# Optimization experiments

Hardware: AMD Instinct MI355X
Metric: run time of the kernel (lower is better)

The kernel has to match this reference:

```python
"""Hybrid post-norm decoder layer with two parallel token mixers (DEPTH layers).

Per layer i (residual stream h of shape (BATCH, SEQ, D_MODEL)):
  z = h @ w_in[i]  -> columns split into [qA | kA | vA | qB | kB | vB | gate_A | gate_B]
  mixer A: MoBA block-sparse causal attention (16 heads x 128, rotary, blocks of 256,
           per-query top-3 fully-past blocks by q . mean(k_block) + own block causal,
           selected blocks gathered)
  mixer B: sliding-window (128) grouped-query attention, 32 q heads / 4 kv heads x 64,
           rotary, learned per-head attention sinks, banded blocks of 128 queries
  merge:   m = sigmoid(gate_A) * (yA @ w_up_a) + sigmoid(gate_B) * (yB @ w_up_b); mix = m @ w_o
  h = LayerNorm1(alpha * h + mix)                       (DeepNorm post-norm)
  h = LayerNorm2(alpha * h + relu(h @ w_ff_up)^2 @ w_ff_down)
  h = h + sigmoid(h @ w_ple_gate) * (p[i] @ w_ple)       (per-layer input embedding)
Inputs: x (BATCH, SEQ, D_MODEL), p (DEPTH, BATCH, SEQ, 256), per-layer weights stacked on a
leading DEPTH axis. Output: (BATCH, SEQ, D_MODEL).
"""
import jax, jax.numpy as jnp
from jax import lax
import numpy as np

D_MODEL = 4096
BATCH = 4
SEQ = 2048
DEPTH = 1

A_HEAD_DIM = 128
A_WIDTH = D_MODEL // 2
A_HEADS = A_WIDTH // A_HEAD_DIM
MOBA_BLOCK = 256
MOBA_TOPK = 3
MOBA_Q_CHUNK = 16
B_HEAD_DIM = 64
B_WIDTH = D_MODEL // 2
B_Q_HEADS = B_WIDTH // B_HEAD_DIM
B_GROUP = 8
B_KV_HEADS = B_Q_HEADS // B_GROUP
B_KV_WIDTH = B_KV_HEADS * B_HEAD_DIM
WINDOW = 128
D_FF = 4 * D_MODEL
PLE_DIM = 256
ROPE_THETA = 10000.0
LN_EPS = 1e-5
DEEPNORM_ALPHA = (2.0 * DEPTH) ** 0.25
DEEPNORM_BETA = (8.0 * DEPTH) ** -0.25
IN_SIZES = (A_WIDTH, A_WIDTH, A_WIDTH, B_WIDTH, B_KV_WIDTH, B_KV_WIDTH, D_MODEL, D_MODEL)
IN_SPLITS = tuple(int(s) for s in np.cumsum(IN_SIZES)[:-1])
IN_TOTAL = int(sum(IN_SIZES))


def rope(x, pos):
    half = x.shape[-1] // 2
    inv_freq = ROPE_THETA ** (-jnp.arange(half, dtype=jnp.float32) / half)
    ang = pos.astype(jnp.float32)[:, None] * inv_freq[None, :]
    cos = jnp.cos(ang).astype(x.dtype)
    sin = jnp.sin(ang).astype(x.dtype)
    x1, x2 = x[..., :half], x[..., half:]
    return jnp.concatenate([x1 * cos - x2 * sin, x1 * sin + x2 * cos], axis=-1)


def layer_norm(x, g, b):
    xf = x.astype(jnp.float32)
    mu = jnp.mean(xf, axis=-1, keepdims=True)
    var = jnp.mean(jnp.square(xf - mu), axis=-1, keepdims=True)
    y = (xf - mu) * lax.rsqrt(var + LN_EPS) * g.astype(jnp.float32) + b.astype(jnp.float32)
    return y.astype(x.dtype)


def moba_attention(q, k, v):
    bsz, n_heads, seq, hd = q.shape
    n_blocks = -(-seq // MOBA_BLOCK)
    pad = n_blocks * MOBA_BLOCK - seq
    k_blocks = jnp.pad(k, ((0, 0), (0, 0), (0, pad), (0, 0))).reshape(bsz, n_heads, n_blocks, MOBA_BLOCK, hd)
    v_blocks = jnp.pad(v, ((0, 0), (0, 0), (0, pad), (0, 0))).reshape(bsz, n_heads, n_blocks, MOBA_BLOCK, hd)
    k_mean = jnp.mean(k_blocks.astype(jnp.float32), axis=3)
    top_k = min(MOBA_TOPK, max(n_blocks - 1, 1))
    scale = hd ** -0.5
    b_idx = jnp.arange(bsz)[:, None, None]
    h_idx = jnp.arange(n_heads)[None, :, None]
    blk_ids = jnp.arange(n_blocks)
    key_offsets = jnp.arange(MOBA_BLOCK)

    def attend_chunk(c):
        q0 = c * MOBA_Q_CHUNK
        qc = lax.dynamic_slice_in_dim(q, q0, MOBA_Q_CHUNK, axis=2)
        blk = q0 // MOBA_BLOCK
        q_pos = q0 + jnp.arange(MOBA_Q_CHUNK)
        gate = jnp.einsum('bhqd,bhnd->bhqn', qc.astype(jnp.float32), k_mean)
        gate = jnp.where(blk_ids < blk, gate, -jnp.inf)
        _, sel = lax.top_k(gate, top_k)
        valid = sel < blk
        flat = sel.reshape(bsz, n_heads, MOBA_Q_CHUNK * top_k)
        k_sel = k_blocks[b_idx, h_idx, flat].reshape(bsz, n_heads, MOBA_Q_CHUNK, top_k, MOBA_BLOCK, hd)
        v_sel = v_blocks[b_idx, h_idx, flat].reshape(bsz, n_heads, MOBA_Q_CHUNK, top_k, MOBA_BLOCK, hd)
        s_sel = jnp.einsum('bhqd,bhqkjd->bhqkj', qc, k_sel, preferred_element_type=jnp.float32) * scale
        s_sel = jnp.where(valid[..., None], s_sel, -jnp.inf)
        k_own = lax.dynamic_index_in_dim(k_blocks, blk, axis=2, keepdims=False)
        v_own = lax.dynamic_index_in_dim(v_blocks, blk, axis=2, keepdims=False)
        s_own = jnp.einsum('bhqd,bhjd->bhqj', qc, k_own, preferred_element_type=jnp.float32) * scale
        k_pos = blk * MOBA_BLOCK + key_offsets
        s_own = jnp.where(k_pos[None, :] <= q_pos[:, None], s_own, -jnp.inf)
        s = jnp.concatenate([s_sel.reshape(bsz, n_heads, MOBA_Q_CHUNK, top_k * MOBA_BLOCK), s_own], axis=-1)
        prob = jax.nn.softmax(s, axis=-1)
        p_sel = prob[..., :top_k * MOBA_BLOCK].reshape(bsz, n_heads, MOBA_Q_CHUNK, top_k, MOBA_BLOCK).astype(v.dtype)
        p_own = prob[..., top_k * MOBA_BLOCK:].astype(v.dtype)
        return (jnp.einsum('bhqkj,bhqkjd->bhqd', p_sel, v_sel)
                + jnp.einsum('bhqj,bhjd->bhqd', p_own, v_own))

    out = lax.map(attend_chunk, jnp.arange(seq // MOBA_Q_CHUNK))
    return out.transpose(1, 2, 0, 3, 4).reshape(bsz, n_heads, seq, hd)


def swa_sink_attention(q, k, v, sinks):
    bsz, n_kv, grp, seq, hd = q.shape
    n_qb = seq // WINDOW
    qb = q.reshape(bsz, n_kv, grp, n_qb, WINDOW, hd)

    def band(t):
        tp = jnp.pad(t, ((0, 0), (0, 0), (WINDOW, 0), (0, 0)))
        prev = tp[:, :, :seq].reshape(bsz, n_kv, n_qb, WINDOW, hd)
        cur = tp[:, :, WINDOW:].reshape(bsz, n_kv, n_qb, WINDOW, hd)
        return jnp.concatenate([prev, cur], axis=3)

    k_band, v_band = band(k), band(v)
    s = jnp.einsum('bkgnqd,bknjd->bkgnqj', qb, k_band, preferred_element_type=jnp.float32) * (hd ** -0.5)
    n = jnp.arange(n_qb)[:, None, None]
    q_abs = n * WINDOW + jnp.arange(WINDOW)[None, :, None]
    k_abs = n * WINDOW + jnp.arange(2 * WINDOW)[None, None, :] - WINDOW
    mask = (k_abs >= 0) & (k_abs <= q_abs) & (q_abs - k_abs < WINDOW)
    s = jnp.where(mask, s, -jnp.inf)
    sink_col = jnp.broadcast_to(sinks.astype(jnp.float32)[None, :, :, None, None, None], s.shape[:-1] + (1,))
    prob = jax.nn.softmax(jnp.concatenate([s, sink_col], axis=-1), axis=-1)[..., :-1]
    out = jnp.einsum('bkgnqj,bknjd->bkgnqd', prob.astype(v.dtype), v_band)
    return out.reshape(bsz, n_kv, grp, seq, hd)


def setup_inputs(seed: int = 0) -> dict:
    key = jax.random.key(seed)
    ks = jax.random.split(key, 16)
    f32 = jnp.float32
    nrm = lambda k, shape, s: jax.random.normal(k, shape, f32) * s
    col_scale = jnp.concatenate([
        jnp.ones((2 * A_WIDTH,), f32), jnp.full((A_WIDTH,), DEEPNORM_BETA, f32),
        jnp.ones((B_WIDTH + B_KV_WIDTH,), f32), jnp.full((B_KV_WIDTH,), DEEPNORM_BETA, f32),
        jnp.ones((2 * D_MODEL,), f32)])
    return {
        'x': nrm(ks[0], (BATCH, SEQ, D_MODEL), 1.0),
        'p': nrm(ks[1], (DEPTH, BATCH, SEQ, PLE_DIM), 1.0),
        'w_in': nrm(ks[2], (DEPTH, D_MODEL, IN_TOTAL), D_MODEL ** -0.5) * col_scale,
        'b_gate': nrm(ks[3], (DEPTH, 2, D_MODEL), 0.02),
        'sinks': nrm(ks[4], (DEPTH, B_Q_HEADS), 0.5),
        'w_up_a': nrm(ks[5], (DEPTH, A_WIDTH, D_MODEL), DEEPNORM_BETA * A_WIDTH ** -0.5),
        'w_up_b': nrm(ks[6], (DEPTH, B_WIDTH, D_MODEL), DEEPNORM_BETA * B_WIDTH ** -0.5),
        'w_o': nrm(ks[7], (DEPTH, D_MODEL, D_MODEL), DEEPNORM_BETA * D_MODEL ** -0.5),
        'ln1_g': 1.0 + nrm(ks[8], (DEPTH, D_MODEL), 0.02),
        'ln1_b': nrm(ks[9], (DEPTH, D_MODEL), 0.02),
        'w_ff_up': nrm(ks[10], (DEPTH, D_MODEL, D_FF), D_MODEL ** -0.5),
        'w_ff_down': nrm(ks[11], (DEPTH, D_FF, D_MODEL), DEEPNORM_BETA * D_FF ** -0.5),
        'ln2_g': 1.0 + nrm(ks[12], (DEPTH, D_MODEL), 0.02),
        'ln2_b': nrm(ks[13], (DEPTH, D_MODEL), 0.02),
        'w_ple': nrm(ks[14], (DEPTH, PLE_DIM, D_MODEL), PLE_DIM ** -0.5),
        'w_ple_gate': nrm(ks[15], (DEPTH, D_MODEL, D_MODEL), D_MODEL ** -0.5),
    }


def reference(x, p, w_in, b_gate, sinks, w_up_a, w_up_b, w_o, ln1_g, ln1_b,
              w_ff_up, w_ff_down, ln2_g, ln2_b, w_ple, w_ple_gate):
    bsz, seq, _ = x.shape
    pos = jnp.arange(seq)
    h = x
    for i in range(DEPTH):
        z = jnp.einsum('bsd,df->bsf', h, w_in[i])
        qa, ka, va, qb, kb, vb, ga, gb = jnp.split(z, IN_SPLITS, axis=-1)
        to_heads_a = lambda t: t.reshape(bsz, seq, A_HEADS, A_HEAD_DIM).transpose(0, 2, 1, 3)
        qa_h, ka_h, va_h = rope(to_heads_a(qa), pos), rope(to_heads_a(ka), pos), to_heads_a(va)
        ya = moba_attention(qa_h, ka_h, va_h).transpose(0, 2, 1, 3).reshape(bsz, seq, A_WIDTH)
        qb_h = rope(qb.reshape(bsz, seq, B_KV_HEADS, B_GROUP, B_HEAD_DIM).transpose(0, 2, 3, 1, 4), pos)
        to_heads_b = lambda t: t.reshape(bsz, seq, B_KV_HEADS, B_HEAD_DIM).transpose(0, 2, 1, 3)
        kb_h, vb_h = rope(to_heads_b(kb), pos), to_heads_b(vb)
        yb = swa_sink_attention(qb_h, kb_h, vb_h, sinks[i].reshape(B_KV_HEADS, B_GROUP))
        yb = yb.transpose(0, 3, 1, 2, 4).reshape(bsz, seq, B_WIDTH)
        gate_a = jax.nn.sigmoid(ga + b_gate[i, 0])
        gate_b = jax.nn.sigmoid(gb + b_gate[i, 1])
        merged = (gate_a * jnp.einsum('bsc,cd->bsd', ya, w_up_a[i])
                  + gate_b * jnp.einsum('bsc,cd->bsd', yb, w_up_b[i]))
        mix = jnp.einsum('bsd,de->bse', merged, w_o[i])
        h = layer_norm(DEEPNORM_ALPHA * h + mix, ln1_g[i], ln1_b[i])
        u = jnp.square(jax.nn.relu(jnp.einsum('bsd,df->bsf', h, w_ff_up[i])))
        ff = jnp.einsum('bsf,fd->bsd', u, w_ff_down[i])
        h = layer_norm(DEEPNORM_ALPHA * h + ff, ln2_g[i], ln2_b[i])
        ple = jnp.einsum('bsp,pd->bsd', p[i], w_ple[i])
        h = h + jax.nn.sigmoid(jnp.einsum('bsd,de->bse', h, w_ple_gate[i])) * ple
    return h
```

## Files before the change

### kernel.hip

```cpp
#include <hip/hip_runtime.h>
#include <cstdio>
#include <cstdint>
#include <cmath>
namespace pg8 {
#define PG8_LAS __attribute__((address_space(3)))
typedef unsigned short bf16_t;
typedef short bf16x8 __attribute__((ext_vector_type(8)));
typedef float f32x4 __attribute__((ext_vector_type(4)));
typedef unsigned u32x4 __attribute__((ext_vector_type(4)));
constexpr int BM = 256, BK = 64, HALF = 128, HTB = HALF * BK * 2  , STAGE_BYTES = 8 * HTB, NXCD = 8, WGM = 8;

__host__ __device__ __forceinline__ int lds_byte(int r, int c) { const int st = (r >> 4) * 2 + (c >> 5), rr = r & 15, cc = c & 31, ob = rr * 64 + cc * 2; return st * 1024 + (ob ^ (((ob >> 9) & 1) << 5)); }
__host__ __device__ __forceinline__ void stage_rc(int b, int& R, int& C) { const int st = b / 1024, sb = b % 1024, swz = sb ^ (((sb >> 9) & 1) << 5); R = (st >> 1) * 16 + swz / 64; C = (st & 1) * 32 + (swz % 64) / 2; }
__host__ __device__ __forceinline__ int perm32(int rho) { const int n = rho >> 4, i = rho & 15; return 8 * (i >> 2) + 4 * n + (i & 3); }

struct Unit { int pm, pn; };
struct Gemm { const bf16_t* A; const bf16_t* Bt; int M, N, K; float oscale; };
typedef int i32x8 __attribute__((ext_vector_type(8)));
typedef int i32x4v __attribute__((ext_vector_type(4)));
__device__ __forceinline__ i32x8 cat16(bf16x8 lo, bf16x8 hi) { const i32x4v a = __builtin_bit_cast(i32x4v, lo), b = __builtin_bit_cast(i32x4v, hi); return __builtin_shufflevector(a, b, 0, 1, 2, 3, 4, 5, 6, 7); }

struct StaticOrder {
    int nM, nN, nwg, G, c;
    __host__ __device__ void init(int M, int N, int G_, int c_) { nM = M / BM; nN = N / BM; nwg = nM * nN; G = G_; c = c_; }
// ... 13 lines not shown
    const f32x2 av = __builtin_elementwise_abs(v), d = av * 0.2316418882f + 1.0f;
    f32x2 t; t.x = __builtin_amdgcn_rcpf(d.x); t.y = __builtin_amdgcn_rcpf(d.y);
    f32x2 q = t * 0.5307027145f + (-0.7265760135f); q = q * t + 0.7107068705f; q = q * t + (-0.142248368f); q = q * t + 0.127414796f; q = q * t;
    const f32x2 s = (v * v) * (-0.72134752044f);
    f32x2 e; e.x = __builtin_amdgcn_exp2f(s.x); e.y = __builtin_amdgcn_exp2f(s.y);
    const f32x2 m = v * (q * e), r = v - m;
    f32x2 o; o.x = v.x < 0.f ? m.x : r.x; o.y = v.y < 0.f ? m.y : r.y; return o;
}

template <int ACT  > struct EpiBf16 {
    static constexpr bool PERM = true, AFTER_DRAIN = false; static_assert(ACT == 0 || ACT == 1, "EpiBf16: ACT is 0 (none) or 1 (gelu_pk)");
    bf16_t* O; int ldc; const float* bias; int split_cols; size_t split_stride; float scale0;
    __device__ __forceinline__ void operator()(const f32x4 (&acc)[2][2][4][2], const Unit& u, int wr, int wc, int fr, int fq) const {
        const int row0 = u.pm * BM + wr * 64 + fr; int colt = u.pn * BM; bf16_t* base = O;
        float sc = 1.f; if (split_cols) { const int t = colt / split_cols; base += (size_t)t * split_stride; colt -= t * split_cols; if (t == 0) sc = scale0; }
        const int col0 = colt + wc * 32 + 8 * fq, bcol0 = u.pn * BM + wc * 32 + 8 * fq;
        f32x4 bv[2][2];
#pragma unroll
        for (int bj = 0; bj < 2; ++bj)
#pragma unroll
            for (int n = 0; n < 2; ++n) bv[bj][n] = bias ? *(const f32x4*)(bias + bcol0 + bj * HALF + 4 * n) : (f32x4){0.f, 0.f, 0.f, 0.f};
#pragma unroll
        for (int ai = 0; ai < 2; ++ai)
#pragma unroll
            for (int m = 0; m < 4; ++m) { bf16_t* rowp = base + (size_t)(row0 + ai * HALF + m * 16) * ldc + col0;
#pragma unroll
                for (int bj = 0; bj < 2; ++bj) { f32x4 v0 = acc[ai][bj][m][0] + bv[bj][0], v1 = acc[ai][bj][m][1] + bv[bj][1];
                    if (ACT == 1) { f32x2 a = gelu_pk((f32x2){v0[0], v0[1]}), b = gelu_pk((f32x2){v0[2], v0[3]}), c = gelu_pk((f32x2){v1[0], v1[1]}), d = gelu_pk((f32x2){v1[2], v1[3]});
                        v0 = (f32x4){a.x, a.y, b.x, b.y}; v1 = (f32x4){c.x, c.y, d.x, d.y}; }
                    v0 = v0 * sc; v1 = v1 * sc; u32x4 w; w.x = cvt_pk_bf16(v0[0], v0[1]); w.y = cvt_pk_bf16(v0[2], v0[3]); w.z = cvt_pk_bf16(v1[0], v1[1]); w.w = cvt_pk_bf16(v1[2], v1[3]);
                    *(u32x4*)(rowp + bj * HALF) = w; } }
    }
};
template <class Epi, class Sched, bool ALIGN_EPI = false, bool SP2 = false, bool F8 = false>
__device__ __forceinline__ void gemm_phase(PG8_LAS unsigned char* lds, const Gemm g, const Sched& S, const Epi& E) {
    int tid_ = threadIdx.x; asm volatile("" : "+v"(tid_));
    const int tid = tid_, wid = __builtin_amdgcn_readfirstlane(tid >> 6), lane = tid & 63, wr = wid >> 2, wc = wid & 3, fr = lane & 15, fq = lane >> 4;
    const int K = g.K, nt = K / BK;
    unsigned voffA[2], voffB[2];
#pragma unroll
    for (int i = 0; i < 2; ++i) { int R, C; stage_rc(tid * 16 + i * 8192, R, C); const int Rb = Epi::PERM ? ((R & ~31) + perm32(R & 31)) : R;
        voffA[i] = (unsigned)(R * K + C) * 2u; voffB[i] = (unsigned)(Rb * K + C) * 2u; }
    const size_t kstep = (size_t)(BK * 2);
    const size_t hstep = (size_t)HALF * K * 2;
    const size_t tstep = 2 * hstep;
    const unsigned ldsw = (unsigned)wid * 1024u;
    const int aoff = lds_byte(wr * 64 + fr, fq * 8), boff = lds_byte(wc * 32 + fr, fq * 8);
#define PG8_SA(b, h) (((b) * 2 + (h)) * HTB)
#define PG8_SB(b, h) ((4 + (b) * 2 + (h)) * HTB)
#define PG8_STAGE(bufoff, gbase, voff) do { _Pragma("unroll") for (int _i = 0; _i < 2; ++_i) \
        __builtin_amdgcn_global_load_lds((const unsigned*)((const char*)(gbase) + (voff)[_i]), (PG8_LAS unsigned*)(lds + (bufoff) + ldsw + _i * 8192), 16, 0, 0); } while (0)
#define PG8_LDA(dst, b, h) do { _Pragma("unroll") for (int m = 0; m < 4; ++m) { if constexpr (F8) dst##8[m] = cat16(*(const PG8_LAS bf16x8*)(lds + PG8_SA(b, h) + aoff + m * 2048), *(const PG8_LAS bf16x8*)(lds + PG8_SA(b, h) + aoff + m * 2048 + 1024)); \
        else { _Pragma("unroll") for (int k = 0; k < 2; ++k) dst[m][k] = *(const PG8_LAS bf16x8*)(lds + PG8_SA(b, h) + aoff + m * 2048 + k * 1024); } } } while (0)
#define PG8_LDB(dst, b, h) do { _Pragma("unroll") for (int n = 0; n < 2; ++n) { if constexpr (F8) dst##8[n] = cat16(*(const PG8_LAS bf16x8*)(lds + PG8_SB(b, h) + boff + n * 2048), *(const PG8_LAS bf16x8*)(lds + PG8_SB(b, h) + boff + n * 2048 + 1024)); \
        else { _Pragma("unroll") for (int k = 0; k < 2; ++k) dst[n][k] = *(const PG8_LAS bf16x8*)(lds + PG8_SB(b, h) + boff + n * 2048 + k * 1024); } } } while (0)
#define PG8_MMA(ai, bj, At, Bt) do { __builtin_amdgcn_s_setprio(1); _Pragma("unroll") for (int m = 0; m < 4; ++m) _Pragma("unroll") for (int n = 0; n < 2; ++n) { \
        if constexpr (F8) asm volatile("v_mfma_f32_16x16x128_f8f6f4 %0, %1, %2, %0" : "+v"(acc[ai][bj][m][n]) : "v"(Bt##8[n]), "v"(At##8[m]));     \
        else { _Pragma("unroll") for (int k = 0; k < 2; ++k) acc[ai][bj][m][n] = __builtin_amdgcn_mfma_f32_16x16x32_bf16(Bt[n][k], At[m][k], acc[ai][bj][m][n], 0, 0, 0); } } \
        __builtin_amdgcn_s_setprio(0); } while (0)
#define PG8_WAIT_V(n) asm volatile("s_waitcnt vmcnt(" #n ")" ::: "memory")
#define PG8_WAIT_L(n) asm volatile("s_waitcnt lgkmcnt(" #n ")" ::: "memory")
#define PG8_BAR __builtin_amdgcn_s_barrier()
#define PG8_SCHED __builtin_amdgcn_sched_barrier(0)
    Unit cur, nxt; int ui = 0;
    if (!S.next(0, cur)) return;
    f32x4 acc[2][2][4][2];
#pragma unroll
    for (int a = 0; a < 2; ++a)
#pragma unroll
        for (int b = 0; b < 2; ++b)
#pragma unroll
            for (int m = 0; m < 4; ++m)
#pragma unroll
                for (int n = 0; n < 2; ++n) acc[a][b][m][n] = (f32x4){0.f, 0.f, 0.f, 0.f};
    bf16x8 At[4][2], B0[2][2], B1[2][2];
    i32x8 At8[4], B08[2], B18[2];
    const char* cA = (const char*)g.A + (size_t)cur.pm * tstep; const char* cB = (const char*)g.Bt + (size_t)cur.pn * tstep;
    S.a_ready(cur);
    if constexpr (SP2) {
        PG8_STAGE(PG8_SB(0, 0), cB, voffB); PG8_STAGE(PG8_SB(0, 1), cB + hstep, voffB); PG8_STAGE(PG8_SA(0, 0), cA, voffA); PG8_STAGE(PG8_SA(0, 1), cA + hstep, voffA);
        if (wr == 1) PG8_BAR;
        PG8_WAIT_V(2); PG8_BAR;
        PG8_STAGE(PG8_SB(1, 0), cB + kstep, voffB); PG8_STAGE(PG8_SA(1, 0), cA + kstep, voffA); PG8_STAGE(PG8_SB(1, 1), cB + hstep + kstep, voffB);
        PG8_WAIT_V(6); PG8_BAR;
    } else {
        PG8_STAGE(PG8_SB(0, 0), cB, voffB); PG8_STAGE(PG8_SA(0, 0), cA, voffA); PG8_STAGE(PG8_SB(0, 1), cB + hstep, voffB); PG8_STAGE(PG8_SA(0, 1), cA + hstep, voffA);
        if (wr == 1) PG8_BAR;
        PG8_WAIT_V(4); PG8_BAR;
        PG8_STAGE(PG8_SB(1, 0), cB + kstep, voffB); PG8_STAGE(PG8_SA(1, 0), cA + kstep, voffA); PG8_STAGE(PG8_SB(1, 1), cB + hstep + kstep, voffB);
        PG8_WAIT_V(6); PG8_BAR;
// ... 16 lines not shown
            PG8_WAIT_V(8); PG8_WAIT_L(0); PG8_BAR; PG8_MMA(0, 0, At, B0); PG8_MMA(0, 1, At, B1); PG8_BAR; PG8_SCHED;
            PG8_LDA(At, 1, 1); PG8_STAGE(PG8_SB(1, 0), b3, voffB); PG8_STAGE(PG8_SB(1, 1), b3 + hstep, voffB); PG8_STAGE(PG8_SA(1, 0), a3, voffA);
            PG8_WAIT_V(8); PG8_WAIT_L(0); PG8_BAR; PG8_MMA(1, 0, At, B0); PG8_MMA(1, 1, At, B1); PG8_BAR; PG8_SCHED;
            } else {
            PG8_LDB(B0, 0, 0); PG8_SCHED; PG8_LDA(At, 0, 0); PG8_STAGE(PG8_SA(1, 1), a1 + hstep, voffA);
            PG8_WAIT_L(8); PG8_BAR; PG8_WAIT_L(0); PG8_MMA(0, 0, At, B0); PG8_BAR; PG8_SCHED;
            PG8_LDB(B1, 0, 1); PG8_STAGE(PG8_SB(0, 0), b2, voffB);
            PG8_BAR; PG8_WAIT_L(0); PG8_MMA(0, 1, At, B1); PG8_BAR;
            PG8_LDA(At, 0, 1); PG8_STAGE(PG8_SA(0, 0), a2, voffA);
            PG8_BAR; PG8_WAIT_L(0); PG8_MMA(1, 0, At, B0); PG8_BAR; PG8_SCHED;
            PG8_STAGE(PG8_SB(0, 1), b2 + hstep, voffB);
            PG8_WAIT_V(6); PG8_BAR; PG8_MMA(1, 1, At, B1); PG8_BAR;
            PG8_LDB(B0, 1, 0); PG8_SCHED; PG8_LDA(At, 1, 0); PG8_STAGE(PG8_SA(0, 1), a2 + hstep, voffA);
            PG8_WAIT_L(8); PG8_BAR; PG8_WAIT_L(0); PG8_MMA(0, 0, At, B0); PG8_BAR; PG8_SCHED;
            PG8_LDB(B1, 1, 1); PG8_STAGE(PG8_SB(1, 0), b3, voffB);
            PG8_BAR; PG8_WAIT_L(0); PG8_MMA(0, 1, At, B1); PG8_BAR;
            PG8_LDA(At, 1, 1); PG8_STAGE(PG8_SA(1, 0), a3, voffA);
            PG8_BAR; PG8_WAIT_L(0); PG8_MMA(1, 0, At, B0); PG8_BAR; PG8_SCHED;
            PG8_STAGE(PG8_SB(1, 1), b3 + hstep, voffB);
            PG8_WAIT_V(6); PG8_BAR; PG8_MMA(1, 1, At, B1); PG8_BAR;
            }
        }
        if constexpr (ALIGN_EPI) { if (wr == 0) PG8_BAR; }
        if constexpr (F8) { asm volatile("s_nop 15\n\ts_nop 15" ::: "memory");
            const float os_ = g.oscale;
#pragma unroll
            for (int a = 0; a < 2; ++a)
#pragma unroll
                for (int b = 0; b < 2; ++b)
#pragma unroll
                    for (int m = 0; m < 4; ++m)
#pragma unroll
                        for (int n = 0; n < 2; ++n) acc[a][b][m][n] = acc[a][b][m][n] * os_; }
        if constexpr (!Epi::AFTER_DRAIN) { E(acc, cur, wr, wc, fr, fq); S.done(cur); }
        if (!has_next) break;
#pragma unroll
        for (int a = 0; a < 2; ++a)
#pragma unroll
            for (int b = 0; b < 2; ++b)
#pragma unroll
                for (int m = 0; m < 4; ++m)
#pragma unroll
                    for (int n = 0; n < 2; ++n) acc[a][b][m][n] = (f32x4){0.f, 0.f, 0.f, 0.f};
        cur = nxt; cA = nA; cB = nB; ++ui;
        if constexpr (ALIGN_EPI) { if (wr == 1) PG8_BAR; }
    }
    PG8_WAIT_V(0);
    if constexpr (!ALIGN_EPI) { if (wr == 0) PG8_BAR; }
    PG8_BAR;
    if constexpr (Epi::AFTER_DRAIN) { E.fused(acc, cur, wr, wc, fr, fq, lds, wid, lane); S.done(cur); }
#undef PG8_SA
#undef PG8_SB
#undef PG8_STAGE
#undef PG8_LDA
#undef PG8_LDB
#undef PG8_MMA
#undef PG8_WAIT_V
#undef PG8_WAIT_L
#undef PG8_BAR
#undef PG8_SCHED
}
}

constexpr int NWAVES = 8;
constexpr int BATCH = 4, SEQ = 2048, DM = 4096, M = BATCH * SEQ;
constexpr int AW = 2048, AHEADS = 16, AD = 128;
// ... 18 lines not shown
constexpr size_t WS_WFFUP = 234 * MiB;
constexpr size_t WS_PLE  = 72 * MiB;
constexpr size_t WS_WFFDN = 362 * MiB;
constexpr size_t WS_XB   = 490 * MiB;
constexpr size_t WS_H1B  = WS_XB;
constexpr size_t WS_PB   = 554 * MiB;
constexpr size_t WS_QA = 558 * MiB, WS_KA = 590 * MiB, WS_VA = 622 * MiB, WS_QB = 654 * MiB, WS_KB = 686 * MiB, WS_VB = 690 * MiB, WS_GA = 694 * MiB, WS_GB = 758 * MiB;
constexpr size_t WS_MG   = WS_QA;
constexpr size_t WS_U    = WS_QA;
constexpr size_t WS_YA = 822 * MiB, WS_YB = 854 * MiB;
constexpr size_t WS_H2B  = WS_YA;
constexpr size_t WS_END  = 886 * MiB;
constexpr int CW_BAR = 4096;
constexpr size_t CB_ST1 = 256 * 1024, CB_ST2 = 384 * 1024, CB_C1F = 512 * 1024, CB_C2F = 640 * 1024, CB_C1G = 768 * 1024, CB_C2G = 800 * 1024;
constexpr size_t WS_CF32 = 3 * MiB + 512 * 1024;
constexpr float FXS = 4294967296.0f;
__device__ __forceinline__ void fx_add(long long* p, float v) { atomicAdd((unsigned long long*)p, (unsigned long long)(long long)(v * FXS)); }

constexpr int RING_OFF = 0, RING_BYTES = 131072;
constexpr int CV_CH = 1056, CV_SLOT = 8 * CV_CH, CV_WAVE = 2 * CV_SLOT;
constexpr int LDSCTL_OFF = 8 * CV_WAVE, MISC_OFF = LDSCTL_OFF + 320;
static_assert(LDSCTL_OFF >= RING_BYTES && LDSCTL_OFF % 16 == 0, "LDS map");
constexpr int LDS_BYTES = 147456;

#define GAS __attribute__((address_space(1)))
#define LAS __attribute__((address_space(3)))
typedef unsigned short bf16;
typedef float f32x4 __attribute__((ext_vector_type(4)));
typedef float f32x2 __attribute__((ext_vector_type(2)));
typedef unsigned u32x4 __attribute__((ext_vector_type(4)));
typedef unsigned u32x2 __attribute__((ext_vector_type(2)));
typedef unsigned char f8;
constexpr float F8S_X = 4.f, F8S_WIN = 512.f, F8S_Y = 64.f, F8S_WUP = 512.f, F8S_MG = 64.f, F8S_WO = 512.f;
__device__ __forceinline__ unsigned pk4f8(float a, float b, float c, float d) {
    a = __builtin_amdgcn_fmed3f(a, -448.f, 448.f); b = __builtin_amdgcn_fmed3f(b, -448.f, 448.f); c = __builtin_amdgcn_fmed3f(c, -448.f, 448.f); d = __builtin_amdgcn_fmed3f(d, -448.f, 448.f);
    unsigned w = 0u; w = __builtin_amdgcn_cvt_pk_fp8_f32(a, b, w, false); w = __builtin_amdgcn_cvt_pk_fp8_f32(c, d, w, true); return w;
}
#define LDS_WAIT() asm volatile("s_waitcnt lgkmcnt(0)" ::: "memory")
#define VM_WAIT() asm volatile("s_waitcnt vmcnt(0)" ::: "memory")

typedef __bf16 bf16x2_t __attribute__((ext_vector_type(2)));
__device__ __forceinline__ unsigned pk2(float lo, float hi) { const f32x2 v = {lo, hi}; const bf16x2_t b = __builtin_convertvector(v, bf16x2_t); return __builtin_bit_cast(unsigned, b); }
__device__ __forceinline__ float bflo(unsigned u) { return __uint_as_float(u << 16); }
__device__ __forceinline__ float bfhi(unsigned u) { return __uint_as_float(u & 0xffff0000u); }
__device__ __forceinline__ float sigmoidf_(float x) { return __builtin_amdgcn_rcpf(1.0f + __expf(-x)); }
__device__ __forceinline__ float wave_sum(float v) {
#pragma unroll
    for (int o = 1; o < 64; o <<= 1) v += __shfl_xor(v, o);
    return v;
}
__device__ __forceinline__ float wave_max(float v) {
#pragma unroll
    for (int o = 1; o < 64; o <<= 1) v = fmaxf(v, __shfl_xor(v, o));
    return v;
}

#define XB_TMO      128
#define XB_XCNT(j)  (256  + 64 * (j))
#define XB_XSUB(j)  (1280 + 64 * (j))
#define XB_XGEN(j)  (2304 + 64 * (j))
#define XB_TOP      3328
#define XB_TOPGEN   3392
#define XCD_BAR_WORDS 3456
#define XB_SPIN_CAP (1u << 18)

__device__ __forceinline__ unsigned xb_ld(unsigned* p)              { return __hip_atomic_load(p, __ATOMIC_RELAXED, __HIP_MEMORY_SCOPE_AGENT); }
// ... 164 lines not shown
#pragma unroll
            for (int m = 0; m < 4; ++m) { const size_t off = (size_t)(row0 + ai * 128 + m * 16) * DM + col0;
#pragma unroll
                for (int bj = 0; bj < 2; ++bj) { const u32x4 g = *(const u32x4*)(Gt + off + bj * 128), t = *(const u32x4*)(TA + off + bj * 128);
                    const f32x4 g0 = {bflo(g.x), bfhi(g.x), bflo(g.y), bfhi(g.y)}, g1 = {bflo(g.z), bfhi(g.z), bflo(g.w), bfhi(g.w)};
                    const f32x4 t0 = {bflo(t.x), bfhi(t.x), bflo(t.y), bfhi(t.y)}, t1 = {bflo(t.z), bfhi(t.z), bflo(t.w), bfhi(t.w)};
                    const f32x4 v0 = t0 + acc[ai][bj][m][0] * g0, v1 = t1 + acc[ai][bj][m][1] * g1;
                    u32x2 w; w.x = pk4f8(v0[0] * F8S_MG, v0[1] * F8S_MG, v0[2] * F8S_MG, v0[3] * F8S_MG); w.y = pk4f8(v1[0] * F8S_MG, v1[1] * F8S_MG, v1[2] * F8S_MG, v1[3] * F8S_MG);
                    *(u32x2*)(MG + off + bj * 128) = w; } }
    }
};
__device__ __forceinline__ f32x2 ln_stats(const long long* st, int row) {
    const double s1 = (double)st[2 * row] * (1.0 / 4294967296.0 / DM), s2 = (double)st[2 * row + 1] * (1.0 / 4294967296.0 / DM);
    const float mean = (float)s1, var = fmaxf((float)(s2 - s1 * s1), 0.f);
    return (f32x2){mean, __builtin_amdgcn_rsqf(var + LN_EPS)};
}
template <bool LN> struct EpiRes {
    static constexpr bool PERM = false, AFTER_DRAIN = false;
    const float* base; float* out; bf16* outb; const long long* st; const float* g; const float* b; long long* stn;
    __device__ __forceinline__ void operator()(const f32x4 (&acc)[2][2][4][2], const Unit& u, int wr, int wc, int fr, int fq) const {
        const int row0 = u.pm * 256 + wr * 64 + fr, col0 = u.pn * 256 + wc * 32 + 4 * fq;
#pragma unroll
        for (int ai = 0; ai < 2; ++ai)
#pragma unroll
            for (int m = 0; m < 4; ++m) { const int row = row0 + ai * 128 + m * 16; const size_t off = (size_t)row * DM + col0;
                f32x2 sr = {0.f, 0.f}; if (LN) sr = ln_stats(st, row);
                float s1 = 0.f, s2 = 0.f;
#pragma unroll
                for (int bj = 0; bj < 2; ++bj)
#pragma unroll
                    for (int n = 0; n < 2; ++n) { const int co = bj * 128 + n * 16; f32x4 t = *(const f32x4*)(base + off + co);
                        if (LN) { const f32x4 gg = *(const f32x4*)(g + col0 + co), bb = *(const f32x4*)(b + col0 + co); t = ((t - sr[0]) * sr[1] * gg + bb) * ALPHA + acc[ai][bj][m][n]; }
                        else t = t * ALPHA + acc[ai][bj][m][n];
                        *(f32x4*)(out + off + co) = t; u32x2 w; w.x = pk2(t[0], t[1]); w.y = pk2(t[2], t[3]); *(u32x2*)(outb + off + co) = w;
                        s1 += (t[0] + t[1]) + (t[2] + t[3]); s2 += (t[0] * t[0] + t[1] * t[1]) + (t[2] * t[2] + t[3] * t[3]); }
                s1 += __shfl_xor(s1, 16); s2 += __shfl_xor(s2, 16); s1 += __shfl_xor(s1, 32); s2 += __shfl_xor(s2, 32);
                if (fq == 0) { fx_add(stn + 2 * row, s1); fx_add(stn + 2 * row + 1, s2); }
                asm volatile("" ::: "memory"); }
    }
};
struct EpiU {
    static constexpr bool PERM = true, AFTER_DRAIN = false;
    bf16* U; const long long* st; const float* c1; const float* c2;
    __device__ __forceinline__ void operator()(const f32x4 (&acc)[2][2][4][2], const Unit& u, int wr, int wc, int fr, int fq) const {
        const int row0 = u.pm * 256 + wr * 64 + fr, col0 = u.pn * 256 + wc * 32 + 8 * fq;
        f32x2 sr[2][4];
#pragma unroll
        for (int ai = 0; ai < 2; ++ai)
#pragma unroll
            for (int m = 0; m < 4; ++m) sr[ai][m] = ln_stats(st, row0 + ai * 128 + m * 16);
#pragma unroll
        for (int bj = 0; bj < 2; ++bj) { const f32x4 c10 = *(const f32x4*)(c1 + col0 + bj * 128), c11 = *(const f32x4*)(c1 + col0 + bj * 128 + 4), c20 = *(const f32x4*)(c2 + col0 + bj * 128), c21 = *(const f32x4*)(c2 + col0 + bj * 128 + 4);
#pragma unroll
            for (int ai = 0; ai < 2; ++ai)
#pragma unroll
                for (int m = 0; m < 4; ++m) { const int row = row0 + ai * 128 + m * 16;
                    f32x4 v0 = (acc[ai][bj][m][0] - c10 * sr[ai][m][0]) * sr[ai][m][1] + c20, v1 = (acc[ai][bj][m][1] - c11 * sr[ai][m][0]) * sr[ai][m][1] + c21;
#pragma unroll
                    for (int j = 0; j < 4; ++j) { const float a = fmaxf(v0[j], 0.f), b = fmaxf(v1[j], 0.f); v0[j] = a * a; v1[j] = b * b; }
                    u32x4 w; w.x = pk2(v0[0], v0[1]); w.y = pk2(v0[2], v0[3]); w.z = pk2(v1[0], v1[1]); w.w = pk2(v1[2], v1[3]);
                    *(u32x4*)(U + (size_t)row * DFF + col0 + bj * 128) = w; }
            asm volatile("" ::: "memory"); }
    }
};
struct EpiPle {
    static constexpr bool PERM = false, AFTER_DRAIN = false;
    bf16* C;
// ... 53 lines not shown
        for (int o = 1; o < 8; o <<= 1) {
#pragma unroll
            for (int c = 0; c < 4; ++c) { a1[c] += __shfl_xor(a1[c], o); a2[c] += __shfl_xor(a2[c], o); } }
        if (kg == 0) {
#pragma unroll
            for (int c = 0; c < 4; ++c) { fx_add(c1 + ns + c, a1[c]); fx_add(c2 + ns + c, a2[c]); } }
    }
}
__device__ __forceinline__ void p0_transpose_item_f8(const float* W, int K, int N, f8* WT, int kb, int nb, int mode, float scale, int lane) {
    const int kg = lane & 7, nq = lane >> 3, k0 = 128 * kb + 16 * kg, ns = 32 * nb + 4 * nq;
    const float* src = W + (size_t)k0 * N + ns;
    f32x4 v[16];
#pragma unroll
    for (int j = 0; j < 16; ++j) v[j] = __builtin_nontemporal_load((const f32x4*)(src + (size_t)j * N)) * scale;
    int drow = ns, dstep = 1;
    if (mode != 0) { const int HW = (mode == 1) ? 128 : 64, half = HW >> 1, hbase = ns & ~(HW - 1), d = ns & (HW - 1), t = d >= half ? 1 : 0, i = d - half * t; drow = hbase + 2 * i + t; dstep = 2; }
#pragma unroll
    for (int c = 0; c < 4; ++c) { u32x4 o; o.x = pk4f8(v[0][c], v[1][c], v[2][c], v[3][c]); o.y = pk4f8(v[4][c], v[5][c], v[6][c], v[7][c]); o.z = pk4f8(v[8][c], v[9][c], v[10][c], v[11][c]); o.w = pk4f8(v[12][c], v[13][c], v[14][c], v[15][c]);
        __builtin_nontemporal_store(o, (u32x4*)(WT + (size_t)(drow + c * dstep) * K + k0)); }
}
struct CvDesc { const float* W; unsigned char* WT; int K, N, kb, nb, kind  , mode; float scale; const float* gf; const float* bfv; long long* c1; long long* c2; };
__device__ __forceinline__ void cv_issue(const CvDesc& d, LAS unsigned char* slot, int lane) {
    const float* src = d.W + (size_t)(64 * d.kb + (lane >> 3)) * d.N + 32 * d.nb + 4 * (lane & 7);
#pragma unroll
    for (int j = 0; j < 8; ++j) __builtin_amdgcn_global_load_lds((const unsigned*)(src + (size_t)(8 * j) * d.N), (LAS unsigned*)(slot + j * CV_CH), 16, 0, 2);
}
__device__ __forceinline__ void cv_finish(const CvDesc& d, const LAS unsigned char* slot, int lane) {
    const int kg = lane & 7, nq = lane >> 3, k0 = 64 * d.kb + 8 * kg, ns = 32 * d.nb + 4 * nq;
    f32x4 v[8];
#pragma unroll
    for (int j = 0; j < 8; ++j) v[j] = *(const LAS f32x4*)(slot + kg * CV_CH + j * 128 + nq * 16);
    int drow = ns, dstep = 1;
    if (d.mode != 0) { const int HW = (d.mode == 1) ? 128 : 64, half = HW >> 1, hbase = ns & ~(HW - 1), dd = ns & (HW - 1), t = dd >= half ? 1 : 0, i = dd - half * t; drow = hbase + 2 * i + t; dstep = 2; }
    if (d.kind == 2) {
        const float sc = d.scale; f8* wt = (f8*)d.WT;
#pragma unroll
        for (int c = 0; c < 4; ++c) { u32x2 o; o.x = pk4f8(v[0][c] * sc, v[1][c] * sc, v[2][c] * sc, v[3][c] * sc); o.y = pk4f8(v[4][c] * sc, v[5][c] * sc, v[6][c] * sc, v[7][c] * sc);
            __builtin_nontemporal_store(o, (u32x2*)(wt + (size_t)(drow + c * dstep) * d.K + k0)); }
    } else {
        bf16* wt = (bf16*)d.WT; f32x4 a1 = {0.f, 0.f, 0.f, 0.f}, a2 = {0.f, 0.f, 0.f, 0.f};
        if (d.kind == 1) {
#pragma unroll
            for (int j = 0; j < 8; ++j) { const float gk = d.gf[k0 + j], bk = d.bfv[k0 + j]; a2 += v[j] * bk; v[j] = v[j] * gk; } }
#pragma unroll
        for (int c = 0; c < 4; ++c) { u32x4 o; o.x = pk2(v[0][c], v[1][c]); o.y = pk2(v[2][c], v[3][c]); o.z = pk2(v[4][c], v[5][c]); o.w = pk2(v[6][c], v[7][c]);
            if (d.kind == 1) a1[c] = ((bflo(o.x) + bfhi(o.x)) + (bflo(o.y) + bfhi(o.y))) + ((bflo(o.z) + bfhi(o.z)) + (bflo(o.w) + bfhi(o.w)));
            __builtin_nontemporal_store(o, (u32x4*)(wt + (size_t)(drow + c * dstep) * d.K + k0)); }
        if (d.kind == 1) {
#pragma unroll
            for (int o = 1; o < 8; o <<= 1) {
#pragma unroll
                for (int c = 0; c < 4; ++c) { a1[c] += __shfl_xor(a1[c], o); a2[c] += __shfl_xor(a2[c], o); } }
            if (kg == 0) {
#pragma unroll
                for (int c = 0; c < 4; ++c) { fx_add(d.c1 + ns + c, a1[c]); fx_add(d.c2 + ns + c, a2[c]); } } }
    }
}
#define CV_RUN(lo_, hi_, cw_, ncw_, DECODE) do { LAS unsigned char* ring_ = L + RING_OFF + wave * CV_WAVE; int it_ = (lo_) + (cw_); \
    if (it_ < (hi_)) { CvDesc dc_ = DECODE(it_); cv_issue(dc_, ring_, lane); int sl_ = 0; \
        for (;;) { const int itn_ = it_ + (ncw_); const bool hn_ = itn_ < (hi_); CvDesc dn_ = dc_; \
            if (hn_) { dn_ = DECODE(itn_); cv_issue(dn_, ring_ + (sl_ ^ 1) * CV_SLOT, lane); asm volatile("s_waitcnt vmcnt(8)" ::: "memory"); } else asm volatile("s_waitcnt vmcnt(0)" ::: "memory"); \
            cv_finish(dc_, ring_ + sl_ * CV_SLOT, lane); asm volatile("s_waitcnt lgkmcnt(0)" ::: "memory"); \
            if (!hn_) break; dc_ = dn_; it_ = itn_; sl_ ^= 1; } } } while (0)
__device__ __forceinline__ void sincos_acc(float a, float& s, float& c) {
    const double x = (double)a, kd = rint(x * 0.63661977236758134308);
    double r = fma(-kd, 1.57079632679489655800e+00, x); r = fma(-kd, 6.12323399573676603587e-17, r);
    const double r2 = r * r;
// ... 218 lines not shown
              ((u32x4*)XB)[c] = w; }
          CVT_ROWS(args.in[1], PB, (size_t)M * PLE / 8);
#undef CVT_ROWS
        }
        VM_WAIT(); __syncthreads();
    }
    SEAM(0);
    if (IN(1)) {
        const bf16* WIN = (const bf16*)(ws + WS_WIN); const float* tabA = (const float*)(ws + WS_TABA); const float* tabB = (const float*)(ws + WS_TABB);
#define P1_CALL(MODE, nrow0, ncols, ...) do { pg8::Gemm g{XB, WIN + (size_t)(nrow0) * (DM / 2), M, (ncols), DM / 2, 1.0f / (F8S_X * F8S_WIN)}; pg8::StaticOrder S; S.init(M, (ncols), G, bx); \
            EpiZ<MODE> E{__VA_ARGS__}; pg8::gemm_phase<EpiZ<MODE>, pg8::StaticOrder, true, true, true>(L + RING_OFF, g, S, E); } while (0)
        P1_CALL(1, 0,    2048, (bf16*)(ws + WS_QA), nullptr, AW, QSCALE_A, tabA, nullptr, nullptr);
        P1_CALL(2, 2048, 2048, (bf16*)(ws + WS_KA), nullptr, AW, 1.0f, tabA, nullptr, (float*)(ws + WS_KMP));
        P1_CALL(0, 4096, 2048, (bf16*)(ws + WS_VA), nullptr, AW, 1.0f, nullptr, nullptr, nullptr);
        P1_CALL(3, 6144, 2048, (bf16*)(ws + WS_QB), nullptr, 2048, QSCALE_B, tabB, nullptr, nullptr);
        P1_CALL(4, 8704, 4096, (bf16*)(ws + WS_GA), nullptr, DM, 1.0f, nullptr, args.in[3], nullptr);
        P1_CALL(4, 12800, 4096, (bf16*)(ws + WS_GB), nullptr, DM, 1.0f, nullptr, args.in[3] + DM, nullptr);
        constexpr int TAILW = (M / 256) * (512 / 256);
        if (bx < TAILW || G <= TAILW) { P1_CALL(5, 8192, 512, (bf16*)(ws + WS_KB), (bf16*)(ws + WS_VB), BKVW, 1.0f, tabB, nullptr, nullptr);
            pg8::Gemm g{PB, (const bf16*)(ws + WS_WPLE), M, DM, PLE}; pg8::StaticOrder S; S.init(M, DM, (G <= TAILW) ? G : TAILW, bx);
            EpiPle E{(bf16*)(ws + WS_PLE)};
            pg8::gemm_phase<EpiPle, pg8::StaticOrder, true, true>(L + RING_OFF, g, S, E); }
#undef P1_CALL
        if (bx >= TAILW || G <= TAILW) {
            constexpr int I_UP = (AW / 64) * (DM / 32), I_O = (DM / 64) * (DM / 32), I_FU = (DM / 64) * (DFF / 32), I_FD = (DFF / 64) * (DM / 32);
            constexpr int NREST = 2 * I_UP + I_O + I_FU + I_FD + I_O;
            const int gw2 = (G <= TAILW) ? gw : (bx - TAILW) * NWAVES + wave, NGW2 = (G <= TAILW) ? NGW : (G - TAILW) * NWAVES;
            auto decr = [&](int it) { CvDesc d{}; d.scale = 1.f; d.mode = 0; int r = it;
                if (r < I_UP) { d.W = args.in[5]; d.WT = ws + WS_WUPA; d.K = AW; d.N = DM; d.kb = r / (DM / 32); d.nb = r % (DM / 32); d.kind = 2; d.scale = F8S_WUP; return d; } r -= I_UP;
                if (r < I_UP) { d.W = args.in[6]; d.WT = ws + WS_WUPB; d.K = AW; d.N = DM; d.kb = r / (DM / 32); d.nb = r % (DM / 32); d.kind = 2; d.scale = F8S_WUP; return d; } r -= I_UP;
                if (r < I_O)  { d.W = args.in[7]; d.WT = ws + WS_WO; d.K = DM; d.N = DM; d.kb = r / (DM / 32); d.nb = r % (DM / 32); d.kind = 2; d.scale = F8S_WO; return d; } r -= I_O;
                if (r < I_FU) { d.W = args.in[10]; d.WT = ws + WS_WFFUP; d.K = DM; d.N = DFF; d.kb = r / (DFF / 32); d.nb = r % (DFF / 32); d.kind = 1; d.gf = args.in[8]; d.bfv = args.in[9]; d.c1 = (long long*)(ws + CB_C1F); d.c2 = (long long*)(ws + CB_C2F); return d; } r -= I_FU;
                if (r < I_FD) { d.W = args.in[11]; d.WT = ws + WS_WFFDN; d.K = DFF; d.N = DM; d.kb = r / (DM / 32); d.nb = r % (DM / 32); d.kind = 0; return d; } r -= I_FD;
                d.W = args.in[15]; d.WT = ws + WS_WPLEG; d.K = DM; d.N = DM; d.kb = r / (DM / 32); d.nb = r % (DM / 32); d.kind = 1; d.gf = args.in[12]; d.bfv = args.in[13]; d.c1 = (long long*)(ws + CB_C1G); d.c2 = (long long*)(ws + CB_C2G); return d; };
            CV_RUN(0, NREST, gw2, NGW2, decr);
            VM_WAIT(); __syncthreads();
        }
    }
    SEAM(1);
    if (IN(2)) {
        { float* cf = (float*)(ws + WS_CF32); const int t = bx * (NWAVES * 64) + tid, T = G * NWAVES * 64;
          for (int i = t; i < 2 * DFF + 2 * DM; i += T) { const long long* srcp = (i < DFF) ? (const long long*)(ws + CB_C1F) + i : (i < 2 * DFF) ? (const long long*)(ws + CB_C2F) + (i - DFF)
                  : (i < 2 * DFF + DM) ? (const long long*)(ws + CB_C1G) + (i - 2 * DFF) : (const long long*)(ws + CB_C2G) + (i - 2 * DFF - DM);
              cf[i] = (float)((double)*srcp * (1.0 / 4294967296.0)); } }
        const int vcu = (G % 8 == 0) ? (bx % 8) * (G / 8) + bx / 8 : bx;
        for (int it = vcu; it < BATCH * AHEADS * 4; it += G) { const int bh = it >> 2, sidx = it & 3;
#pragma unroll 1
            for (int k = 0; k < 2; ++k) moba_unit(bh >> 4, bh & 15, k ? sidx : 7 - sidx, (const bf16*)(ws + WS_QA), (const bf16*)(ws + WS_KA), (const bf16*)(ws + WS_VA), (const float*)(ws + WS_KMP), (f8*)(ws + WS_YA), L + RING_OFF, tid); }
#pragma unroll 1
        for (int it = vcu; it < BATCH * BKVH * (SEQ / WIN); it += G) swa_unit(it >> 6, (it >> 4) & 3, it & 15, (const bf16*)(ws + WS_QB), (const bf16*)(ws + WS_KB), (const bf16*)(ws + WS_VB), args.in[4], (f8*)(ws + WS_YB), L + RING_OFF, tid);
        VM_WAIT(); __syncthreads();
    }
    SEAM(2);
    if (IN(3)) {
        { pg8::Gemm g{(const bf16*)(ws + WS_YA), (const bf16*)(ws + WS_WUPA), M, DM, AW / 2, 1.0f / (F8S_Y * F8S_WUP)}; pg8::StaticOrder S; S.init(M, DM, G, bx);
          EpiTA E{(bf16*)(ws + WS_TA), (const bf16*)(ws + WS_GA)};
          pg8::gemm_phase<EpiTA, pg8::StaticOrder, true, true, true>(L + RING_OFF, g, S, E); }
        VM_WAIT(); __syncthreads();
        { pg8::Gemm g{(const bf16*)(ws + WS_YB), (const bf16*)(ws + WS_WUPB), M, DM, AW / 2, 1.0f / (F8S_Y * F8S_WUP)}; pg8::StaticOrder S; S.init(M, DM, G, bx);
          EpiMG E{(const bf16*)(ws + WS_TA), (const bf16*)(ws + WS_GB), (f8*)(ws + WS_MG)};
          pg8::gemm_phase<EpiMG, pg8::StaticOrder, true, true, true>(L + RING_OFF, g, S, E); }
    }
    SEAM(3);
    if (IN(4)) {
        pg8::Gemm g{(const bf16*)(ws + WS_MG), (const bf16*)(ws + WS_WO), M, DM, DM / 2, 1.0f / (F8S_MG * F8S_WO)}; pg8::StaticOrder S; S.init(M, DM, G, bx);
        EpiRes<false> E{x, args.out, (bf16*)(ws + WS_H1B), nullptr, nullptr, nullptr, (long long*)(ws + CB_ST1)};
        pg8::gemm_phase<EpiRes<false>, pg8::StaticOrder, true, true, true>(L + RING_OFF, g, S, E);
    }
    do { if (IN(4) && IN(6)) xcd_barrier(bar); } while (0);
    if (IN(6)) {
        pg8::Gemm g{(const bf16*)(ws + WS_H1B), (const bf16*)(ws + WS_WFFUP), M, DFF, DM}; pg8::StaticOrder S; S.init(M, DFF, G, bx);
        EpiU E{(bf16*)(ws + WS_U), (const long long*)(ws + CB_ST1), (const float*)(ws + WS_CF32), (const float*)(ws + WS_CF32) + DFF};
        pg8::gemm_phase<EpiU, pg8::StaticOrder, true, true>(L + RING_OFF, g, S, E);
    }
    SEAM(6);
    if (IN(7)) {
        pg8::Gemm g{(const bf16*)(ws + WS_U), (const bf16*)(ws + WS_WFFDN), M, DM, DFF}; pg8::StaticOrder S; S.init(M, DM, G, bx);
        EpiRes<true> E{args.out, args.out, (bf16*)(ws + WS_H2B), (const long long*)(ws + CB_ST1), args.in[8], args.in[9], (long long*)(ws + CB_ST2)};
        pg8::gemm_phase<EpiRes<true>, pg8::StaticOrder, true, true>(L + RING_OFF, g, S, E);
    }
    do { if (IN(7) && IN(9)) xcd_barrier(bar); } while (0);
    if (IN(9)) {
        { pg8::Gemm g{(const bf16*)(ws + WS_H2B), (const bf16*)(ws + WS_WPLEG), M, DM, DM}; pg8::StaticOrder S; S.init(M, DM, G, bx);
          EpiFinal E{(const bf16*)(ws + WS_PLE), args.out, (const long long*)(ws + CB_ST2), args.in[12], args.in[13], (const float*)(ws + WS_CF32) + 2 * DFF, (const float*)(ws + WS_CF32) + 2 * DFF + DM};
          pg8::gemm_phase<EpiFinal, pg8::StaticOrder, true, true>(L + RING_OFF, g, S, E); }
    }
#undef IN
#undef SEAM
}

#ifndef MK_PER_PHASE
#define MK_PER_PHASE 0
#endif
extern "C" void kernel_launch(void* const* d_in, const int* in_sizes, int n_in, void* d_out, int out_size, void* d_ws, size_t ws_size, hipStream_t stream) {
    static int grid = 0;
    if (grid == 0) {
        if (n_in != 16 || in_sizes[0] != M * DM || out_size != M * DM || ws_size < WS_END) { fprintf(stderr, "kernel_launch: unexpected shapes (n_in %d, in0 %d, out %d, ws %zu < %zu); nothing launched\n", n_in, n_in > 0 ? in_sizes[0] : -1, out_size, ws_size, (size_t)WS_END); grid = -1; return; }
        int dev = 0, cus = 0, per_cu = 0;
        if (hipGetDevice(&dev) != hipSuccess || hipDeviceGetAttribute(&cus, hipDeviceAttributeMultiprocessorCount, dev) != hipSuccess) { grid = -1; return; }
        if (hipFuncSetAttribute((const void*)mk_fwd, hipFuncAttributeMaxDynamicSharedMemorySize, LDS_BYTES) != hipSuccess) { fprintf(stderr, "kernel_launch: hipFuncSetAttribute failed\n"); grid = -1; return; }
        if (hipOccupancyMaxActiveBlocksPerMultiprocessor(&per_cu, (const void*)mk_fwd, NWAVES * 64, LDS_BYTES) != hipSuccess || per_cu < 1) fprintf(stderr, "kernel_launch: occupancy query reports %d workgroups per CU\n", per_cu);
        (void)hipGetLastError();
        grid = cus;
    }
    if (grid < 0) return;
    if (hipMemsetAsync((char*)d_ws + WS_CTL, 0, CTL_ZERO_BYTES, stream) != hipSuccess) return;
    Args a{};
    for (int i = 0; i < 16; ++i) a.in[i] = (const float*)d_in[i];
    a.out = (float*)d_out; a.ws = (unsigned char*)d_ws;
    for (int i = 0; i < 64; ++i) a.invf[i] = (float)pow(10000.0, -(double)i / 64.0);
#if MK_PER_PHASE
#ifndef MK_DUP_MASK
#define MK_DUP_MASK 0
#endif
#ifndef MK_DUP_REPS
#define MK_DUP_REPS 2
#endif
    for (int ph = 0; ph < NPH; ++ph) { a.ph_lo = ph; a.ph_hi = ph + 1; const int reps = ((MK_DUP_MASK >> ph) & 1) ? MK_DUP_REPS : 1;
// ... 8 lines not shown
```

Before: 3.156 ms.

## Quantize PLE gate GEMM to int8 with i8 MFMA and folded LayerNorm

Switches the final per-layer-embedding gate GEMM (h2 @ w_ple_gate) from bf16 to int8. The LN2 epilogue writes the activations as scaled int8, the weight conversion pass writes the gamma-scaled weight as int8 and accumulates the correction sums, and the GEMM runs v_mfma_i32_16x16x64_i8 over K/2 byte-pairs with dequantization in the epilogue. The aim is to halve operand bytes and use the faster int8 matrix path. The cost is quantization error from fixed scales, which could clip outliers.

Result: faster. 3.036 ms (-3.8%).

```diff
diff --git a/kernel.hip b/kernel.hip
--- a/kernel.hip
+++ b/kernel.hip
@@ -69,10 +69,11 @@
                     *(u32x4*)(rowp + bj * HALF) = w; } }
     }
 };
-template <class Epi, class Sched, bool ALIGN_EPI = false, bool SP2 = false, bool F8 = false>
+template <class Epi, class Sched, bool ALIGN_EPI = false, bool SP2 = false, int QM = 0>
 __device__ __forceinline__ void gemm_phase(PG8_LAS unsigned char* lds, const Gemm g, const Sched& S, const Epi& E) {
     int tid_ = threadIdx.x; asm volatile("" : "+v"(tid_));
     const int tid = tid_, wid = __builtin_amdgcn_readfirstlane(tid >> 6), lane = tid & 63, wr = wid >> 2, wc = wid & 3, fr = lane & 15, fq = lane >> 4;
+    constexpr bool F8 = (QM == 1), I8 = (QM == 2);
     const int K = g.K, nt = K / BK;
     unsigned voffA[2], voffB[2];
 #pragma unroll
@@ -93,6 +94,7 @@
         else { _Pragma("unroll") for (int k = 0; k < 2; ++k) dst[n][k] = *(const PG8_LAS bf16x8*)(lds + PG8_SB(b, h) + boff + n * 2048 + k * 1024); } } } while (0)
 #define PG8_MMA(ai, bj, At, Bt) do { __builtin_amdgcn_s_setprio(1); _Pragma("unroll") for (int m = 0; m < 4; ++m) _Pragma("unroll") for (int n = 0; n < 2; ++n) { \
         if constexpr (F8) asm volatile("v_mfma_f32_16x16x128_f8f6f4 %0, %1, %2, %0" : "+v"(acc[ai][bj][m][n]) : "v"(Bt##8[n]), "v"(At##8[m]));     \
+        else if constexpr (I8) { _Pragma("unroll") for (int k = 0; k < 2; ++k) asm volatile("v_mfma_i32_16x16x64_i8 %0, %1, %2, %0" : "+v"(acc[ai][bj][m][n]) : "v"(Bt[n][k]), "v"(At[m][k])); } \
         else { _Pragma("unroll") for (int k = 0; k < 2; ++k) acc[ai][bj][m][n] = __builtin_amdgcn_mfma_f32_16x16x32_bf16(Bt[n][k], At[m][k], acc[ai][bj][m][n], 0, 0, 0); } } \
         __builtin_amdgcn_s_setprio(0); } while (0)
 #define PG8_WAIT_V(n) asm volatile("s_waitcnt vmcnt(" #n ")" ::: "memory")
@@ -175,6 +177,15 @@
                     for (int m = 0; m < 4; ++m)
 #pragma unroll
                         for (int n = 0; n < 2; ++n) acc[a][b][m][n] = acc[a][b][m][n] * os_; }
+        if constexpr (I8) { asm volatile("s_nop 15\n\ts_nop 15" ::: "memory"); const float os_ = g.oscale;
+#pragma unroll
+            for (int a = 0; a < 2; ++a)
+#pragma unroll
+                for (int b = 0; b < 2; ++b)
+#pragma unroll
+                    for (int m = 0; m < 4; ++m)
+#pragma unroll
+                        for (int n = 0; n < 2; ++n) { const i32x4v iv = __builtin_bit_cast(i32x4v, acc[a][b][m][n]); acc[a][b][m][n] = (f32x4){(float)iv[0], (float)iv[1], (float)iv[2], (float)iv[3]} * os_; } }
         if constexpr (!Epi::AFTER_DRAIN) { E(acc, cur, wr, wc, fr, fq); S.done(cur); }
         if (!has_next) break;
 #pragma unroll
@@ -259,6 +270,11 @@
 typedef unsigned u32x2 __attribute__((ext_vector_type(2)));
 typedef unsigned char f8;
 constexpr float F8S_X = 4.f, F8S_WIN = 512.f, F8S_Y = 64.f, F8S_WUP = 512.f, F8S_MG = 64.f, F8S_WO = 512.f;
+constexpr float I8S_T2 = 20.f, I8S_WG = 1800.f;
+__device__ __forceinline__ unsigned pk4i8(float a, float b, float c, float d) {
+    const int ia = (int)__builtin_rintf(__builtin_amdgcn_fmed3f(a, -127.f, 127.f)), ib = (int)__builtin_rintf(__builtin_amdgcn_fmed3f(b, -127.f, 127.f)), ic = (int)__builtin_rintf(__builtin_amdgcn_fmed3f(c, -127.f, 127.f)), id = (int)__builtin_rintf(__builtin_amdgcn_fmed3f(d, -127.f, 127.f));
+    return ((unsigned)ia & 0xffu) | (((unsigned)ib & 0xffu) << 8) | (((unsigned)ic & 0xffu) << 16) | ((unsigned)id << 24);
+}
 __device__ __forceinline__ unsigned pk4f8(float a, float b, float c, float d) {
     a = __builtin_amdgcn_fmed3f(a, -448.f, 448.f); b = __builtin_amdgcn_fmed3f(b, -448.f, 448.f); c = __builtin_amdgcn_fmed3f(c, -448.f, 448.f); d = __builtin_amdgcn_fmed3f(d, -448.f, 448.f);
     unsigned w = 0u; w = __builtin_amdgcn_cvt_pk_fp8_f32(a, b, w, false); w = __builtin_amdgcn_cvt_pk_fp8_f32(c, d, w, true); return w;
@@ -489,7 +505,9 @@
                     for (int n = 0; n < 2; ++n) { const int co = bj * 128 + n * 16; f32x4 t = *(const f32x4*)(base + off + co);
                         if (LN) { const f32x4 gg = *(const f32x4*)(g + col0 + co), bb = *(const f32x4*)(b + col0 + co); t = ((t - sr[0]) * sr[1] * gg + bb) * ALPHA + acc[ai][bj][m][n]; }
                         else t = t * ALPHA + acc[ai][bj][m][n];
-                        *(f32x4*)(out + off + co) = t; u32x2 w; w.x = pk2(t[0], t[1]); w.y = pk2(t[2], t[3]); *(u32x2*)(outb + off + co) = w;
+                        *(f32x4*)(out + off + co) = t;
+                        if (LN) *(unsigned*)((unsigned char*)outb + off + co) = pk4i8(t[0] * I8S_T2, t[1] * I8S_T2, t[2] * I8S_T2, t[3] * I8S_T2);
+                        else { u32x2 w; w.x = pk2(t[0], t[1]); w.y = pk2(t[2], t[3]); *(u32x2*)(outb + off + co) = w; }
                         s1 += (t[0] + t[1]) + (t[2] + t[3]); s2 += (t[0] * t[0] + t[1] * t[1]) + (t[2] * t[2] + t[3] * t[3]); }
                 s1 += __shfl_xor(s1, 16); s2 += __shfl_xor(s2, 16); s1 += __shfl_xor(s1, 32); s2 += __shfl_xor(s2, 32);
                 if (fq == 0) { fx_add(stn + 2 * row, s1); fx_add(stn + 2 * row + 1, s2); }
@@ -609,7 +627,23 @@
     for (int j = 0; j < 8; ++j) v[j] = *(const LAS f32x4*)(slot + kg * CV_CH + j * 128 + nq * 16);
     int drow = ns, dstep = 1;
     if (d.mode != 0) { const int HW = (d.mode == 1) ? 128 : 64, half = HW >> 1, hbase = ns & ~(HW - 1), dd = ns & (HW - 1), t = dd >= half ? 1 : 0, i = dd - half * t; drow = hbase + 2 * i + t; dstep = 2; }
-    if (d.kind == 2) {
+    if (d.kind == 3) {
+        const float sc = d.scale, isc = 1.0f / d.scale; unsigned char* wt = d.WT; f32x4 a1 = {0.f, 0.f, 0.f, 0.f}, a2 = {0.f, 0.f, 0.f, 0.f};
+#pragma unroll
+        for (int j = 0; j < 8; ++j) { const float gk = d.gf[k0 + j], bk = d.bfv[k0 + j]; a2 += v[j] * bk; v[j] = v[j] * (gk * sc);
+#pragma unroll
+            for (int c = 0; c < 4; ++c) { v[j][c] = __builtin_rintf(__builtin_amdgcn_fmed3f(v[j][c], -127.f, 127.f)); a1[c] += v[j][c]; } }
+#pragma unroll
+        for (int c = 0; c < 4; ++c) { u32x2 o; o.x = pk4i8(v[0][c], v[1][c], v[2][c], v[3][c]); o.y = pk4i8(v[4][c], v[5][c], v[6][c], v[7][c]);
+            __builtin_nontemporal_store(o, (u32x2*)(wt + (size_t)(drow + c * dstep) * d.K + k0)); }
+#pragma unroll
+        for (int o = 1; o < 8; o <<= 1) {
+#pragma unroll
+            for (int c = 0; c < 4; ++c) { a1[c] += __shfl_xor(a1[c], o); a2[c] += __shfl_xor(a2[c], o); } }
+        if (kg == 0) {
+#pragma unroll
+            for (int c = 0; c < 4; ++c) { fx_add(d.c1 + ns + c, a1[c] * isc); fx_add(d.c2 + ns + c, a2[c]); } }
+    } else if (d.kind == 2) {
         const float sc = d.scale; f8* wt = (f8*)d.WT;
 #pragma unroll
         for (int c = 0; c < 4; ++c) { u32x2 o; o.x = pk4f8(v[0][c] * sc, v[1][c] * sc, v[2][c] * sc, v[3][c] * sc); o.y = pk4f8(v[4][c] * sc, v[5][c] * sc, v[6][c] * sc, v[7][c] * sc);
@@ -894,7 +928,7 @@
                 if (r < I_O)  { d.W = args.in[7]; d.WT = ws + WS_WO; d.K = DM; d.N = DM; d.kb = r / (DM / 32); d.nb = r % (DM / 32); d.kind = 2; d.scale = F8S_WO; return d; } r -= I_O;
                 if (r < I_FU) { d.W = args.in[10]; d.WT = ws + WS_WFFUP; d.K = DM; d.N = DFF; d.kb = r / (DFF / 32); d.nb = r % (DFF / 32); d.kind = 1; d.gf = args.in[8]; d.bfv = args.in[9]; d.c1 = (long long*)(ws + CB_C1F); d.c2 = (long long*)(ws + CB_C2F); return d; } r -= I_FU;
                 if (r < I_FD) { d.W = args.in[11]; d.WT = ws + WS_WFFDN; d.K = DFF; d.N = DM; d.kb = r / (DM / 32); d.nb = r % (DM / 32); d.kind = 0; return d; } r -= I_FD;
-                d.W = args.in[15]; d.WT = ws + WS_WPLEG; d.K = DM; d.N = DM; d.kb = r / (DM / 32); d.nb = r % (DM / 32); d.kind = 1; d.gf = args.in[12]; d.bfv = args.in[13]; d.c1 = (long long*)(ws + CB_C1G); d.c2 = (long long*)(ws + CB_C2G); return d; };
+                d.W = args.in[15]; d.WT = ws + WS_WPLEG; d.K = DM; d.N = DM; d.kb = r / (DM / 32); d.nb = r % (DM / 32); d.kind = 3; d.scale = I8S_WG; d.gf = args.in[12]; d.bfv = args.in[13]; d.c1 = (long long*)(ws + CB_C1G); d.c2 = (long long*)(ws + CB_C2G); return d; };
             CV_RUN(0, NREST, gw2, NGW2, decr);
             VM_WAIT(); __syncthreads();
         }
@@ -943,9 +977,9 @@
     }
     do { if (IN(7) && IN(9)) xcd_barrier(bar); } while (0);
     if (IN(9)) {
-        { pg8::Gemm g{(const bf16*)(ws + WS_H2B), (const bf16*)(ws + WS_WPLEG), M, DM, DM}; pg8::StaticOrder S; S.init(M, DM, G, bx);
+        { pg8::Gemm g{(const bf16*)(ws + WS_H2B), (const bf16*)(ws + WS_WPLEG), M, DM, DM / 2, 1.0f / (I8S_T2 * I8S_WG)}; pg8::StaticOrder S; S.init(M, DM, G, bx);
           EpiFinal E{(const bf16*)(ws + WS_PLE), args.out, (const long long*)(ws + CB_ST2), args.in[12], args.in[13], (const float*)(ws + WS_CF32) + 2 * DFF, (const float*)(ws + WS_CF32) + 2 * DFF + DM};
-          pg8::gemm_phase<EpiFinal, pg8::StaticOrder, true, true>(L + RING_OFF, g, S, E); }
+          pg8::gemm_phase<EpiFinal, pg8::StaticOrder, true, true, 2>(L + RING_OFF, g, S, E); }
     }
 #undef IN
 #undef SEAM
```
